# Performance work log

Measured on AMD Instinct MI355X. Metric: run time of the kernel, lower is better.

## Reference

```python
import jax, jax.numpy as jnp
from jax import lax

D_MODEL = 1024
BATCH = 2
SEQ = 8192
DEPTH = 2

CTX_LEN = 256
GRID_W = 64
ROPE_THETA = 10000.0
NORM_EPS = 1e-6

RET_HEADS = 4
RET_DK = 32
RET_DV = 64
RET_CHUNK = 128
RET_WIDTH = RET_HEADS * RET_DV
MLA_HEADS = 8
MLA_Q_RANK = 384
MLA_KV_RANK = 256
MLA_NOPE = 64
MLA_ROPE = 32
MLA_DV = 64
MLA_SCALE = (MLA_NOPE + MLA_ROPE) ** -0.5
ATTN_BLOCK = 128
MLA_WIDTH = MLA_HEADS * MLA_DV
POOL_WINDOWS = (2, 4, 8, 16)
POOL_GROUP = 64
POOL_WIDTH = 4 * POOL_GROUP

MIX_WIDTH = RET_WIDTH + MLA_WIDTH + POOL_WIDTH
IN_SECTIONS = (RET_HEADS * RET_DK, RET_HEADS * RET_DK, RET_WIDTH, RET_WIDTH,
               MLA_Q_RANK, MLA_KV_RANK, MLA_ROPE, POOL_WIDTH)
IN_WIDTH = 2 * RET_HEADS * RET_DK + 2 * RET_WIDTH + MLA_Q_RANK + MLA_KV_RANK + MLA_ROPE + POOL_WIDTH

D_FF = 2816
CONV_WIDTH = 3


def rms_norm(x, g):
    xf = x.astype(jnp.float32)
    y = xf * lax.rsqrt(jnp.mean(xf * xf, axis=-1, keepdims=True) + NORM_EPS)
    return (y * g.astype(jnp.float32)).astype(x.dtype)


def modulate(h, shift, scale):
    return h * (1.0 + scale) + shift


def split_in_proj(p):
    offs = []
    acc = 0
    for s in IN_SECTIONS[:-1]:
        acc += s
        offs.append(acc)
    return jnp.split(p, offs, axis=-1)


def split_heads(t, n_heads):
    B, T, _ = t.shape
    return t.reshape(B, T, n_heads, -1).transpose(0, 2, 1, 3)


def merge_heads(t):
    B, H, T, d = t.shape
    return t.transpose(0, 2, 1, 3).reshape(B, T, H * d)


def axial_rope_tables(rows, rot_dim):
    row = jnp.repeat(jnp.arange(rows, dtype=jnp.float32), GRID_W)
    col = jnp.tile(jnp.arange(GRID_W, dtype=jnp.float32), rows)
    n_freq = rot_dim // 4
    inv = ROPE_THETA ** (-jnp.arange(n_freq, dtype=jnp.float32) / n_freq)
    ang = jnp.concatenate([row[:, None] * inv, col[:, None] * inv], axis=-1)
    return jnp.cos(ang), jnp.sin(ang)


def apply_rope(x, cos, sin):
    xf = x.astype(jnp.float32)
    h = xf.shape[-1] // 2
    x1, x2 = xf[..., :h], xf[..., h:]
    return jnp.concatenate([x1 * cos - x2 * sin, x2 * cos + x1 * sin], axis=-1).astype(x.dtype)


def retention_chunkwise(q, k, v, log_g, s0, include_diag):
    B, H, T, _ = q.shape
    dv = v.shape[-1]
    n = T // RET_CHUNK
    idx = jnp.arange(RET_CHUNK, dtype=jnp.float32)
    diff = idx[:, None] - idx[None, :]
    mask = diff >= (0.0 if include_diag else 1.0)
    dmat = jnp.where(mask, jnp.exp(log_g[:, None, None] * jnp.maximum(diff, 0.0)), 0.0)
    q_dec = jnp.exp(log_g[:, None] * (idx + 1.0))[:, :, None]
    k_dec = jnp.exp(log_g[:, None] * (RET_CHUNK - 1.0 - idx))[:, :, None]
    c_dec = jnp.exp(log_g * RET_CHUNK)[:, None, None]

    def chunks(t):
        return jnp.moveaxis(t.reshape(B, H, n, RET_CHUNK, t.shape[-1]), 2, 0)

    def step(s, inp):
        qi, ki, vi = inp
        a = jnp.einsum('bhqd,bhkd->bhqk', qi, ki) * dmat
        o = jnp.einsum('bhqk,bhkv->bhqv', a, vi) + jnp.einsum('bhqd,bhdv->bhqv', qi * q_dec, s)
        s = s * c_dec + jnp.einsum('bhkd,bhkv->bhdv', ki * k_dec, vi)
        return s, o

    _, o = lax.scan(step, s0, (chunks(q), chunks(k), chunks(v)))
    return jnp.moveaxis(o, 0, 2).reshape(B, H, T, dv)


def retention_mixer(lat, ctx, decay_f, decay_b, cos, sin, with_ctx_out):
    log_gf = jax.nn.log_sigmoid(decay_f.astype(jnp.float32))
    log_gb = jax.nn.log_sigmoid(decay_b.astype(jnp.float32))

    def ret_q(q, rotate):
        q = split_heads(q, RET_HEADS).astype(jnp.float32)
        return apply_rope(q, cos, sin) if rotate else q

    def ret_kv(k, v, rotate):
        k = split_heads(k, RET_HEADS).astype(jnp.float32) * (RET_DK ** -0.5)
        if rotate:
            k = apply_rope(k, cos, sin)
        return k, split_heads(v, RET_HEADS).astype(jnp.float32)

    def bidir(q, k, v, s_f, s_b):
        fwd = retention_chunkwise(q, k, v, log_gf, s_f, True)
        bwd = retention_chunkwise(jnp.flip(q, 2), jnp.flip(k, 2), jnp.flip(v, 2), log_gb, s_b, False)
        return fwd + jnp.flip(bwd, 2)

    def finish(o, g):
        o = o * lax.rsqrt(jnp.mean(o * o, axis=-1, keepdims=True) + NORM_EPS)
        return (merge_heads(o) * jax.nn.silu(g.astype(jnp.float32))).astype(g.dtype)

    kc, vc = ret_kv(ctx[1], ctx[2], False)
    tc = kc.shape[2]
    m = jnp.arange(tc, dtype=jnp.float32)
    s_f = jnp.einsum('bhmd,bhme->bhde', kc * jnp.exp(log_gf[:, None] * (tc - 1.0 - m))[:, :, None], vc)
    s_b = jnp.einsum('bhmd,bhme->bhde', kc * jnp.exp(log_gb[:, None] * m)[:, :, None], vc)

    ql = ret_q(lat[0], True)
    kl, vl = ret_kv(lat[1], lat[2], True)
    y_lat = finish(bidir(ql, kl, vl, s_f, s_b), lat[3])
    y_ctx = None
    if with_ctx_out:
        z = jnp.zeros_like(s_f)
        y_ctx = finish(bidir(ret_q(ctx[0], False), kc, vc, z, z), ctx[3])
    return y_lat, y_ctx


def mla_attend(qn, qr, kn, kr, v):
    s = jnp.einsum('bhqd,bhkd->bhqk', qn, kn) + jnp.einsum('bhqr,bkr->bhqk', qr, kr)
    p = jax.nn.softmax(s.astype(jnp.float32) * MLA_SCALE, axis=-1)
    return jnp.einsum('bhqk,bhkd->bhqd', p.astype(v.dtype), v)


def mla_mixer(lat, ctx, q_norm_g, w_uq, kv_norm_g, w_ukv, cos, sin, with_ctx_out):

    def queries(cq, rotate):
        B, T, _ = cq.shape
        q = (rms_norm(cq, q_norm_g) @ w_uq).reshape(B, T, MLA_HEADS, MLA_NOPE + MLA_ROPE).transpose(0, 2, 1, 3)
        qn, qr = q[..., :MLA_NOPE], q[..., MLA_NOPE:]
        return qn, (apply_rope(qr, cos, sin) if rotate else qr)

    def keys_values(ckv, kr, rotate):
        B, T, _ = ckv.shape
        kv = (rms_norm(ckv, kv_norm_g) @ w_ukv).reshape(B, T, MLA_HEADS, MLA_NOPE + MLA_DV).transpose(0, 2, 1, 3)
        kr = apply_rope(kr, cos, sin) if rotate else kr
        return kv[..., :MLA_NOPE], kr, kv[..., MLA_NOPE:]

    kn_c, kr_c, v_c = keys_values(ctx[1], ctx[2], False)
    kn_l, kr_l, v_l = keys_values(lat[1], lat[2], True)
    kn = jnp.concatenate([kn_c, kn_l], axis=2)
    kr = jnp.concatenate([kr_c, kr_l], axis=1)
    v = jnp.concatenate([v_c, v_l], axis=2)

    qn, qr = queries(lat[0], True)
    B, H, T, _ = qn.shape
    nb = T // ATTN_BLOCK

    def blocks(t):
        return jnp.moveaxis(t.reshape(B, H, nb, ATTN_BLOCK, t.shape[-1]), 2, 0)

    o = lax.map(lambda qb: mla_attend(qb[0], qb[1], kn, kr, v), (blocks(qn), blocks(qr)))
    y_lat = merge_heads(jnp.moveaxis(o, 0, 2).reshape(B, H, T, MLA_DV))
    y_ctx = None
    if with_ctx_out:
        qn_c, qr_c = queries(ctx[0], False)
        y_ctx = merge_heads(mla_attend(qn_c, qr_c, kn_c, kr_c, v_c))
    return y_lat, y_ctx


def pool_mixer(x, pool_w, pool_scale):
    B, T, _ = x.shape
    xf = x.astype(jnp.float32)
    cs = jnp.pad(jnp.cumsum(xf, axis=1), ((0, 0), (1, 0), (0, 0)))
    t = jnp.arange(T)
    parts = []
    for gi, w in enumerate(POOL_WINDOWS):
        sl = slice(gi * POOL_GROUP, (gi + 1) * POOL_GROUP)
        lo = jnp.clip(t - w // 2, 0, T)
        hi = jnp.clip(t + w - w // 2, 0, T)
        csg = cs[:, :, sl]
        mean = (csg[:, hi] - csg[:, lo]) / (hi - lo).astype(jnp.float32)[None, :, None]
        parts.append(mean - xf[:, :, sl])
    d = jnp.stack(parts, axis=2)
    y = jnp.einsum('btgc,gcd->btgd', d, pool_w.astype(jnp.float32)).reshape(B, T, POOL_WIDTH)
    return (y * pool_scale.astype(jnp.float32)).astype(x.dtype)


def conv_ffn(h, w_up, conv_w, conv_b, w_down):
    u = h @ w_up
    up = jnp.pad(u, ((0, 0), (1, 1), (0, 0)))
    u = up[:, :-2] * conv_w[0] + up[:, 1:-1] * conv_w[1] + up[:, 2:] * conv_w[2] + conv_b
    a, b = jnp.split(u, 2, axis=-1)
    return (jax.nn.silu(a) * b) @ w_down


def trunk_layer(x, xc, mod, mod_c, norm1_g, w_in, ret_decay_f, ret_decay_b, mla_q_norm_g, w_uq,
                mla_kv_norm_g, w_ukv, pool_w, pool_scale, w_out, norm2_g, w_up, conv_w, conv_b, w_down,
                cos_r, sin_r, cos_m, sin_m, with_ctx_out):
    sh1, sc1, g1, sh2, sc2, g2 = jnp.split(mod, 6, axis=-1)
    sh1c, sc1c, g1c, sh2c, sc2c, g2c = jnp.split(mod_c, 6, axis=-1)
    p = split_in_proj(modulate(rms_norm(x, norm1_g), sh1, sc1) @ w_in)
    pc = split_in_proj(modulate(rms_norm(xc, norm1_g), sh1c, sc1c) @ w_in)

    y_ret, y_ret_c = retention_mixer((p[0], p[1], p[2], p[3]), (pc[0], pc[1], pc[2], pc[3]),
                                     ret_decay_f, ret_decay_b, cos_r, sin_r, with_ctx_out)
    y_mla, y_mla_c = mla_mixer((p[4], p[5], p[6]), (pc[4], pc[5], pc[6]), mla_q_norm_g, w_uq,
                               mla_kv_norm_g, w_ukv, cos_m, sin_m, with_ctx_out)
    y_pool = pool_mixer(p[7], pool_w, pool_scale)

    x = x + g1 * (jnp.concatenate([y_ret, y_mla, y_pool], axis=-1) @ w_out)
    x = x + g2 * conv_ffn(modulate(rms_norm(x, norm2_g), sh2, sc2), w_up, conv_w, conv_b, w_down)
    if with_ctx_out:
        y_pool_c = pool_mixer(pc[7], pool_w, pool_scale)
        xc = xc + g1c * (jnp.concatenate([y_ret_c, y_mla_c, y_pool_c], axis=-1) @ w_out)
        xc = xc + g2c * conv_ffn(modulate(rms_norm(xc, norm2_g), sh2c, sc2c), w_up, conv_w, conv_b, w_down)
    return x, xc


def setup_inputs(seed: int = 0) -> dict:
    key = jax.random.key(seed)
    ks = jax.random.split(key, 24)
    f32 = jnp.float32
    L = DEPTH

    def nrm(k, shape, scale):
        return jax.random.normal(k, shape, f32) * scale

    def gain(k, shape):
        return 1.0 + 0.02 * jax.random.normal(k, shape, f32)

    heads = jnp.arange(RET_HEADS, dtype=f32)
    decay_logit = jnp.log(jnp.exp2(5.0 + heads) - 1.0)
    return {
        'x': nrm(ks[0], (BATCH, SEQ, D_MODEL), 1.0),
        'c': nrm(ks[1], (BATCH, D_MODEL), 1.0),
        'ctx': nrm(ks[2], (BATCH, CTX_LEN, D_MODEL), 1.0),
        'c_ctx': nrm(ks[3], (D_MODEL,), 1.0),
        'w_mod': nrm(ks[4], (L, D_MODEL, 6 * D_MODEL), 0.5 * D_MODEL ** -0.5),
        'b_mod': nrm(ks[5], (L, 6 * D_MODEL), 0.01),
        'norm1_g': gain(ks[6], (L, D_MODEL)),
        'w_in': nrm(ks[7], (L, D_MODEL, IN_WIDTH), D_MODEL ** -0.5),
        'ret_decay_f': decay_logit + nrm(ks[8], (L, RET_HEADS), 0.1),
        'ret_decay_b': decay_logit + nrm(ks[9], (L, RET_HEADS), 0.1),
        'mla_q_norm_g': gain(ks[10], (L, MLA_Q_RANK)),
        'w_uq': nrm(ks[11], (L, MLA_Q_RANK, MLA_HEADS * (MLA_NOPE + MLA_ROPE)), MLA_Q_RANK ** -0.5),
        'mla_kv_norm_g': gain(ks[12], (L, MLA_KV_RANK)),
# ... rest of the reference not shown
```

## Files before the change

### kernel.hip

```cpp
#include <hip/hip_runtime.h>
#include <hip/hip_cooperative_groups.h>
#include <cstdio>
#include <cstdint>
namespace cg = cooperative_groups;

#ifndef MK_MULTI
#define MK_MULTI 0
#endif

namespace pg8 {
#define PG8_LAS __attribute__((address_space(3)))
typedef unsigned short bf16_t;
typedef short bf16x8 __attribute__((ext_vector_type(8)));
typedef float f32x4 __attribute__((ext_vector_type(4)));
typedef unsigned u32x4 __attribute__((ext_vector_type(4)));
constexpr int BM = 256, BK = 64, HALF = 128, HTB = HALF * BK * 2  , STAGE_BYTES = 8 * HTB, NXCD = 8, WGM = 8;

__host__ __device__ __forceinline__ int lds_byte(int r, int c) { const int st = (r >> 4) * 2 + (c >> 5), rr = r & 15, cc = c & 31, ob = rr * 64 + cc * 2; return st * 1024 + (ob ^ (((ob >> 9) & 1) << 5)); }
__host__ __device__ __forceinline__ void stage_rc(int b, int& R, int& C) { const int st = b / 1024, sb = b % 1024, swz = sb ^ (((sb >> 9) & 1) << 5); R = (st >> 1) * 16 + swz / 64; C = (st & 1) * 32 + (swz % 64) / 2; }
__host__ __device__ __forceinline__ int perm32(int rho) { const int n = rho >> 4, i = rho & 15; return 8 * (i >> 2) + 4 * n + (i & 3); }

struct Unit { int pm, pn; };
struct Gemm { const bf16_t* A; const bf16_t* Bt; int M, N, K, lda, ldb; };

struct StaticOrder {
    int nM, nN, nwg, G, c, skip;
    __host__ __device__ void init(int M, int N, int G_, int c_, int skip_ = 0) { nM = M / BM; nN = N / BM; nwg = nM * nN; G = G_; c = c_; skip = skip_; }
    __host__ __device__ bool next(int i, Unit& u) const {
        const long L = (long)i * G + c; if (L >= nwg) return false;
        int wgid = (int)L; { const int q = nwg / NXCD, r = nwg % NXCD, xcd = wgid % NXCD, off = wgid / NXCD; wgid = (xcd < r ? xcd * (q + 1) : r * (q + 1) + (xcd - r) * q) + off; }
        const int nig = WGM * nN, gid = wgid / nig, fm = gid * WGM, gsz = (nM - fm) < WGM ? (nM - fm) : WGM;
        u.pm = fm + ((wgid % nig) % gsz); u.pn = (wgid % nig) / gsz; if (skip) u.pm += 1 + (u.pm >= 32 ? 1 : 0); return true;
    }
    __device__ __forceinline__ void a_ready(const Unit&) const {}
    __device__ __forceinline__ void done(const Unit&) const {}
};

__device__ __forceinline__ unsigned cvt_pk_bf16(float lo, float hi) { unsigned r; asm volatile("v_cvt_pk_bf16_f32 %0, %1, %2" : "=v"(r) : "v"(lo), "v"(hi)); return r; }

struct EpiStore {
    static constexpr bool PERM = true, AFTER_DRAIN = false;
    bf16_t* O; int ldc; int ncols; float scale;
    __device__ __forceinline__ void operator()(const f32x4 (&acc)[2][2][4][2], const Unit& u, int wr, int wc, int fr, int fq) const {
        const int row0 = u.pm * BM + wr * 64 + fr; const int col0 = u.pn * BM + wc * 32 + 8 * fq;
#pragma unroll
        for (int ai = 0; ai < 2; ++ai)
#pragma unroll
            for (int m = 0; m < 4; ++m) { bf16_t* rowp = O + (size_t)(row0 + ai * HALF + m * 16) * ldc + col0;
#pragma unroll
                for (int bj = 0; bj < 2; ++bj) { if (col0 + bj * HALF < ncols) {
                    f32x4 v0 = acc[ai][bj][m][0] * scale, v1 = acc[ai][bj][m][1] * scale;
                    u32x4 w; w.x = cvt_pk_bf16(v0[0], v0[1]); w.y = cvt_pk_bf16(v0[2], v0[3]); w.z = cvt_pk_bf16(v1[0], v1[1]); w.w = cvt_pk_bf16(v1[2], v1[3]);
                    *(u32x4*)(rowp + bj * HALF) = w; } } }
    }
};
struct EpiResid {
    static constexpr bool PERM = false, AFTER_DRAIN = false;
    float* X; const float* gate; int row_tile0;
    __device__ __forceinline__ void operator()(const f32x4 (&acc)[2][2][4][2], const Unit& u, int wr, int wc, int fr, int fq) const {
        const int tpm = u.pm + row_tile0; const int bb = tpm / 33, jj = tpm - bb * 33; const float* gv = gate + (jj == 0 ? 2 : bb) * 6144;
        const int col0 = u.pn * BM + wc * 32 + 4 * fq;
#pragma unroll
        for (int ai = 0; ai < 2; ++ai)
#pragma unroll
            for (int m = 0; m < 4; ++m) { float* rowp = X + (size_t)(tpm * BM + ai * HALF + wr * 64 + m * 16 + fr) * 1024 + col0;
#pragma unroll
                for (int bj = 0; bj < 2; ++bj) {
#pragma unroll
                    for (int n = 0; n < 2; ++n) { f32x4* q = (f32x4*)(rowp + bj * HALF + n * 16); const f32x4 gq = *(const f32x4*)(gv + col0 + bj * HALF + n * 16); f32x4 xv = *q; xv = xv + gq * acc[ai][bj][m][n]; *q = xv; }
                    asm volatile("" ::: "memory"); } }
    }
};

template <class Epi, class Sched, bool ALIGN_EPI = false, bool SP2 = false>
__device__ __forceinline__ void gemm_phase(PG8_LAS unsigned char* lds, const Gemm g, const Sched& S, const Epi& E) {
    int tid = threadIdx.x; asm volatile("" : "+v"(tid));
    const int wid = __builtin_amdgcn_readfirstlane(tid >> 6), lane = tid & 63, wr = wid >> 2, wc = wid & 3, fr = lane & 15, fq = lane >> 4;
    int K = g.K; asm volatile("" : "+s"(K));
    const int nt = K / BK;
    unsigned voffA[2], voffB[2];
#pragma unroll
    for (int i = 0; i < 2; ++i) { int R, C; stage_rc(tid * 16 + i * 8192, R, C); const int Rb = Epi::PERM ? ((R & ~31) + perm32(R & 31)) : R;
        voffA[i] = (unsigned)(R * g.lda + C) * 2u; voffB[i] = (unsigned)(Rb * g.ldb + C) * 2u; }
    const size_t kstep = (size_t)(BK * 2);
    const size_t hstepA = (size_t)HALF * g.lda * 2, hstepB = (size_t)HALF * g.ldb * 2;
    const size_t tstepA = 2 * hstepA, tstepB = 2 * hstepB;
    const unsigned ldsw = (unsigned)wid * 1024u;
    const int aoff = lds_byte(wr * 64 + fr, fq * 8), boff = lds_byte(wc * 32 + fr, fq * 8);
#define PG8_SA(b, h) (((b) * 2 + (h)) * HTB)
#define PG8_SB(b, h) ((4 + (b) * 2 + (h)) * HTB)
#define PG8_STAGE(bufoff, gbase, voff) do { _Pragma("unroll") for (int _i = 0; _i < 2; ++_i) \
        __builtin_amdgcn_global_load_lds((const unsigned*)((const char*)(gbase) + (voff)[_i]), (PG8_LAS unsigned*)(lds + (bufoff) + ldsw + _i * 8192), 16, 0, 0); } while (0)
#define PG8_LDA(dst, b, h) do { _Pragma("unroll") for (int m = 0; m < 4; ++m) _Pragma("unroll") for (int k = 0; k < 2; ++k) dst[m][k] = *(const PG8_LAS bf16x8*)(lds + PG8_SA(b, h) + aoff + m * 2048 + k * 1024); } while (0)
#define PG8_LDB(dst, b, h) do { _Pragma("unroll") for (int n = 0; n < 2; ++n) _Pragma("unroll") for (int k = 0; k < 2; ++k) dst[n][k] = *(const PG8_LAS bf16x8*)(lds + PG8_SB(b, h) + boff + n * 2048 + k * 1024); } while (0)
#define PG8_MMA(ai, bj, At, Bt) do { __builtin_amdgcn_s_setprio(1); _Pragma("unroll") for (int m = 0; m < 4; ++m) _Pragma("unroll") for (int n = 0; n < 2; ++n) _Pragma("unroll") for (int k = 0; k < 2; ++k) \
        acc[ai][bj][m][n] = __builtin_amdgcn_mfma_f32_16x16x32_bf16(Bt[n][k], At[m][k], acc[ai][bj][m][n], 0, 0, 0); __builtin_amdgcn_s_setprio(0); } while (0)
#define PG8_WAIT_V(n) asm volatile("s_waitcnt vmcnt(" #n ")" ::: "memory")
#define PG8_WAIT_L(n) asm volatile("s_waitcnt lgkmcnt(" #n ")" ::: "memory")
#define PG8_BAR __builtin_amdgcn_s_barrier()
#define PG8_SCHED __builtin_amdgcn_sched_barrier(0)
    Unit cur, nxt; int ui = 0;
    if (!S.next(0, cur)) return;
    f32x4 acc[2][2][4][2];
#pragma unroll
    for (int a = 0; a < 2; ++a)
#pragma unroll
        for (int b = 0; b < 2; ++b)
#pragma unroll
            for (int m = 0; m < 4; ++m)
#pragma unroll
                for (int n = 0; n < 2; ++n) acc[a][b][m][n] = (f32x4){0.f, 0.f, 0.f, 0.f};
    bf16x8 At[4][2], B0[2][2], B1[2][2];
    const char* cA = (const char*)g.A + (size_t)cur.pm * tstepA; const char* cB = (const char*)g.Bt + (size_t)cur.pn * tstepB;
    S.a_ready(cur);
    if constexpr (SP2) {
        PG8_STAGE(PG8_SB(0, 0), cB, voffB); PG8_STAGE(PG8_SB(0, 1), cB + hstepB, voffB); PG8_STAGE(PG8_SA(0, 0), cA, voffA); PG8_STAGE(PG8_SA(0, 1), cA + hstepA, voffA);
        if (wr == 1) PG8_BAR;
        PG8_WAIT_V(2); PG8_BAR;
        PG8_STAGE(PG8_SB(1, 0), cB + kstep, voffB); PG8_STAGE(PG8_SA(1, 0), cA + kstep, voffA); PG8_STAGE(PG8_SB(1, 1), cB + hstepB + kstep, voffB);
        PG8_WAIT_V(6); PG8_BAR;
    } else {
        PG8_STAGE(PG8_SB(0, 0), cB, voffB); PG8_STAGE(PG8_SA(0, 0), cA, voffA); PG8_STAGE(PG8_SB(0, 1), cB + hstepB, voffB); PG8_STAGE(PG8_SA(0, 1), cA + hstepA, voffA);
// ... 36 lines not shown
            PG8_LDA(At, 1, 1); PG8_STAGE(PG8_SA(1, 0), a3, voffA);
            PG8_BAR; PG8_WAIT_L(0); PG8_MMA(1, 0, At, B0); PG8_BAR; PG8_SCHED;
            PG8_STAGE(PG8_SB(1, 1), b3 + hstepB, voffB);
            PG8_WAIT_V(6); PG8_BAR; PG8_MMA(1, 1, At, B1); PG8_BAR;
            }
        }
        if constexpr (ALIGN_EPI) { if (wr == 0) PG8_BAR; }
        if constexpr (!Epi::AFTER_DRAIN) { E(acc, cur, wr, wc, fr, fq); S.done(cur); }
        if (!has_next) break;
#pragma unroll
        for (int a = 0; a < 2; ++a)
#pragma unroll
            for (int b = 0; b < 2; ++b)
#pragma unroll
                for (int m = 0; m < 4; ++m)
#pragma unroll
                    for (int n = 0; n < 2; ++n) acc[a][b][m][n] = (f32x4){0.f, 0.f, 0.f, 0.f};
        cur = nxt; cA = nA; cB = nB; ++ui;
        if constexpr (ALIGN_EPI) { if (wr == 1) PG8_BAR; }
    }
    PG8_WAIT_V(0);
    if constexpr (!ALIGN_EPI) { if (wr == 0) PG8_BAR; }
    PG8_BAR;
    if constexpr (Epi::AFTER_DRAIN) { E.fused(acc, cur, wr, wc, fr, fq, lds, wid, lane); S.done(cur); }
#undef PG8_SA
#undef PG8_SB
#undef PG8_STAGE
#undef PG8_LDA
#undef PG8_LDB
#undef PG8_MMA
#undef PG8_WAIT_V
#undef PG8_WAIT_L
#undef PG8_BAR
#undef PG8_SCHED
}
}

#define DEV __device__ __forceinline__
#define LAS __attribute__((address_space(3)))
typedef unsigned short bf16_t;
typedef short bf16x8 __attribute__((ext_vector_type(8)));
typedef float f32x4 __attribute__((ext_vector_type(4)));
typedef float f32x2 __attribute__((ext_vector_type(2)));
typedef float f32x16 __attribute__((ext_vector_type(16)));
typedef unsigned u32x4 __attribute__((ext_vector_type(4)));
typedef unsigned u32x2 __attribute__((ext_vector_type(2)));

constexpr int R = 16896, RB = 8448, NCTX = 256, TL = 8192, DM = 1024, INW = 1696, DFF = 2816, HFF = 1408;
constexpr int NWG_T = 512;
constexpr float EPS = 1e-6f;
constexpr int LDS_BYTES = 147456;
constexpr size_t OFF_X = 0, OFF_HN = 69206016, OFF_W = 103809024, OFF_MOD = 152174592, OFF_ROPE = 152436736, OFF_OV = 153485312;
constexpr size_t OV_Q = 0, OV_KN = 25952256, OV_VT = 43253760, OV_SLOC = 60555264, OV_SIN = 69206016, OV_U = 0;
constexpr size_t WS_NEED = 250000128 + 16384;
constexpr size_t W_IN = 0, W_UQ = 1835008, W_KN = 2129920, W_V = 2260992, W_OUT = 2392064, W_UP = 3440640, W_DN = 9207808, W_LAYER = 12091392;

struct Params {
    const float *x, *c, *ctx, *c_ctx, *w_mod, *b_mod, *norm1_g, *w_in, *ret_decay_f, *ret_decay_b, *mla_q_norm_g, *w_uq, *mla_kv_norm_g, *w_ukv,
        *pool_w, *pool_scale, *w_out, *norm2_g, *w_up, *conv_w, *conv_b, *w_down, *final_norm_g;
    float* out; unsigned char* ws; int ph_lo, ph_hi;
};

DEV int otid() { int t = threadIdx.x; asm volatile("" : "+v"(t)); return t; }
DEV float bf2f(unsigned short x) { return __uint_as_float((unsigned)x << 16); }
DEV unsigned f2bf(float f) { unsigned u = __float_as_uint(f); return (u + 0x7fffu + ((u >> 16) & 1u)) >> 16; }
DEV unsigned pk2(float lo, float hi) { return f2bf(lo) | (f2bf(hi) << 16); }
DEV float wave_sum(float v) {
#pragma unroll
    for (int o = 1; o < 64; o <<= 1) v += __shfl_xor(v, o);
    return v;
}
DEV float siluf(float x) { return x / (1.0f + __expf(-x)); }
DEV int crow(int r, int hi) { return (r & 3) + 8 * (r >> 2) + 4 * hi; }
DEV bf16x8 pack8(float a0, float a1, float a2, float a3, float a4, float a5, float a6, float a7) {
    u32x4 w; w.x = pg8::cvt_pk_bf16(a0, a1); w.y = pg8::cvt_pk_bf16(a2, a3); w.z = pg8::cvt_pk_bf16(a4, a5); w.w = pg8::cvt_pk_bf16(a6, a7);
    return __builtin_bit_cast(bf16x8, w);
}
DEV int row_mi(int r) { const int b = r / RB; const int s = r - b * RB; return s < NCTX ? 2 : b; }

DEV void transpose_item(const float* W, int K, int Nsrc, bf16_t* WT, int n0, int cs, int k0, float* scr, int lane) {
#pragma unroll
    for (int i = 0; i < 32; ++i) { const int kk = 2 * i + (lane >> 5); scr[kk * 33 + (lane & 31)] = cs >= 0 ? W[(size_t)(k0 + kk) * Nsrc + cs + (lane & 31)] : 0.f; }
    asm volatile("s_waitcnt lgkmcnt(0)" ::: "memory");
    const int c = lane & 7;
#pragma unroll
    for (int j = 0; j < 4; ++j) { const int n = (lane >> 3) + 8 * j; const float* s = scr + (8 * c) * 33 + n;
        u32x4 o; o.x = pk2(s[0 * 33], s[1 * 33]); o.y = pk2(s[2 * 33], s[3 * 33]); o.z = pk2(s[4 * 33], s[5 * 33]); o.w = pk2(s[6 * 33], s[7 * 33]);
        *(u32x4*)(WT + (size_t)(n0 + n) * K + k0 + 8 * c) = o; }
    asm volatile("s_waitcnt lgkmcnt(0)" ::: "memory");
}
DEV int map_in(int n0) { return n0 < 1440 ? n0 : (n0 < INW ? -2 : -1); }
DEV int map_kn(int n0) { return (n0 >> 6) * 128 + (n0 & 63); }
DEV int map_v(int n0) { return (n0 >> 6) * 128 + 64 + (n0 & 63); }
DEV int map_up(int n0) { const int hf = n0 / DFF, w = n0 - hf * DFF; return w < HFF ? hf * HFF + w : DFF + hf * HFF + (w - HFF); }

DEV void phase_prep(const Params& p, unsigned char* lds) {
    const int tid = otid(), lane = tid & 63, wid = tid >> 6;
    unsigned char* ws = p.ws;
    { f32x2* rope = (f32x2*)(ws + OFF_ROPE);
      for (int idx = blockIdx.x * NWG_T + tid; idx < TL * 16; idx += gridDim.x * NWG_T) { const int t = idx >> 4, i = idx & 15; const int pos = i < 8 ? (t >> 6) : (t & 63);
          const float inv = exp2f(-(float)(i & 7) * 0.125f * 13.287712379549449f); const float ang = (float)pos * inv; f32x2 cs; cs.x = __cosf(ang); cs.y = __sinf(ang); rope[idx] = cs; } }
    { float* scv = (float*)lds;
      float* red = scv + 3 * 1024;
      for (int i = tid; i < 3 * 1024; i += NWG_T) { const int v = i >> 10, k = i & 1023; const float cv = v < 2 ? p.c[v * 1024 + k] : p.c_ctx[k]; scv[i] = siluf(cv); }
      __syncthreads();
      float* modv = (float*)(ws + OFF_MOD);
      for (int it = blockIdx.x; it < 192; it += gridDim.x) { const int l = it / 96, col0 = (it % 96) * 64;
          const float* wm = p.w_mod + (size_t)l * 1024 * 6144 + col0 + lane; float a0 = 0.f, a1 = 0.f, a2 = 0.f;
#pragma unroll 16
          for (int k = wid * 128; k < wid * 128 + 128; ++k) { const float w = wm[(size_t)k * 6144]; a0 += scv[k] * w; a1 += scv[1024 + k] * w; a2 += scv[2048 + k] * w; }
          red[(wid * 3 + 0) * 64 + lane] = a0; red[(wid * 3 + 1) * 64 + lane] = a1; red[(wid * 3 + 2) * 64 + lane] = a2;
          __syncthreads();
          if (tid < 192) { const int v = tid >> 6, cl = tid & 63; float s = 0.f;
#pragma unroll
              for (int w = 0; w < 8; ++w) s += red[(w * 3 + v) * 64 + cl];
              modv[((size_t)l * 3 + v) * 6144 + col0 + cl] = s + p.b_mod[l * 6144 + col0 + cl]; }
          __syncthreads(); }
    }
    { float* scr = (float*)(lds + 32768 + wid * 8704);
      const int gw = blockIdx.x * 8 + wid, NGW = gridDim.x * 8;
      constexpr int I_IN = 16 * 56, I_UQ = 6 * 24, I_KN = 4 * 16, I_V = 4 * 16, I_OUT = 16 * 32, I_UP = 16 * 176, I_DN = 44 * 32, I_L = I_IN + I_UQ + I_KN + I_V + I_OUT + I_UP + I_DN;
      for (int it = gw; it < 2 * I_L; it += NGW) { const int l = it / I_L; int r = it - l * I_L; bf16_t* wl = (bf16_t*)(ws + OFF_W) + (size_t)l * W_LAYER;
          const float* src; int K, Nsrc, nbn, mp; size_t doff;
          if (r < I_IN) { src = p.w_in + (size_t)l * 1024 * INW; K = 1024; Nsrc = INW; nbn = 56; mp = 1; doff = W_IN; }
          else if ((r -= I_IN) < I_UQ) { src = p.w_uq + (size_t)l * 384 * 768; K = 384; Nsrc = 768; nbn = 24; mp = 0; doff = W_UQ; }
          else if ((r -= I_UQ) < I_KN) { src = p.w_ukv + (size_t)l * 256 * 1024; K = 256; Nsrc = 1024; nbn = 16; mp = 2; doff = W_KN; }
          else if ((r -= I_KN) < I_V) { src = p.w_ukv + (size_t)l * 256 * 1024; K = 256; Nsrc = 1024; nbn = 16; mp = 3; doff = W_V; }
          else if ((r -= I_V) < I_OUT) { src = p.w_out + (size_t)l * 1024 * 1024; K = 1024; Nsrc = 1024; nbn = 32; mp = 0; doff = W_OUT; }
          else if ((r -= I_OUT) < I_UP) { src = p.w_up + (size_t)l * 1024 * 5632; K = 1024; Nsrc = 5632; nbn = 176; mp = 4; doff = W_UP; }
          else { r -= I_UP; src = p.w_down + (size_t)l * DFF * 1024; K = DFF; Nsrc = 1024; nbn = 32; mp = 0; doff = W_DN; }
          const int kb = r / nbn, nb = r - kb * nbn, n0 = nb * 32;
          const int cs = mp == 0 ? n0 : mp == 1 ? map_in(n0) : mp == 2 ? map_kn(n0) : mp == 3 ? map_v(n0) : map_up(n0);
          if (cs != -2) transpose_item(src, K, Nsrc, wl + doff, n0, cs, kb * 64, scr, lane); }
    }
    { for (int idx = blockIdx.x * NWG_T + tid; idx < 2 * 1024 * 256; idx += gridDim.x * NWG_T) { const int n = idx & 255, k = (idx >> 8) & 1023, l = idx >> 18; const int g = n >> 6, d = n & 63;
          const float* wr = p.w_in + ((size_t)l * 1024 + k) * INW + 1440 + g * 64; const float* pw = p.pool_w + ((size_t)(l * 4 + g) * 64) * 64 + d; float s = 0.f;
#pragma unroll 8
          for (int c = 0; c < 64; ++c) s += wr[c] * pw[c * 64];
          ((bf16_t*)(ws + OFF_W) + (size_t)l * W_LAYER + W_IN)[(size_t)(1440 + n) * 1024 + k] = (bf16_t)f2bf(s * p.pool_scale[l * 256 + n]); } }
}

DEV void phase_norm(const Params& p, int l, int which, bool first) {
    const int tid = otid(); const int lane = tid & 63, wid = tid >> 6; const int gw = blockIdx.x * 8 + wid, NGW = gridDim.x * 8;
    float* X = (float*)(p.ws + OFF_X); bf16_t* HN = (bf16_t*)(p.ws + OFF_HN);
    const float* modv = (const float*)(p.ws + OFF_MOD) + (size_t)l * 3 * 6144;
    const float* g = (which == 0 ? p.norm1_g : p.norm2_g) + l * 1024;
    for (int r = gw; r < R; r += NGW) {
        const int b = r / RB, s = r - b * RB; const int mi = s < NCTX ? 2 : b;
        const float* src = first ? (s < NCTX ? p.ctx + ((size_t)b * NCTX + s) * 1024 : p.x + ((size_t)b * TL + (s - NCTX)) * 1024) : X + (size_t)r * 1024;
        const f32x4* xr = (const f32x4*)src + lane; f32x4 v[4]; float ss = 0.f;
#pragma unroll
        for (int j = 0; j < 4; ++j) { v[j] = xr[64 * j]; ss += (v[j].x * v[j].x + v[j].y * v[j].y) + (v[j].z * v[j].z + v[j].w * v[j].w); }
        if (first) { f32x4* xo = (f32x4*)(X + (size_t)r * 1024) + lane;
#pragma unroll
            for (int j = 0; j < 4; ++j) xo[64 * j] = v[j]; }
        const float rs = rsqrtf(wave_sum(ss) * (1.f / 1024.f) + EPS);
        const float* mv = modv + mi * 6144 + (which == 0 ? 0 : 3072);
        u32x2* o8 = (u32x2*)(HN + (size_t)r * 1024) + lane;
#pragma unroll
        for (int j = 0; j < 4; ++j) { const f32x4 gg = ((const f32x4*)g)[lane + 64 * j], sh = ((const f32x4*)mv)[lane + 64 * j], sc = ((const f32x4*)(mv + 1024))[lane + 64 * j];
            const f32x4 y = v[j] * rs * gg; const f32x4 h = y * (sc + 1.0f) + sh; u32x2 w; w.x = pk2(h.x, h.y); w.y = pk2(h.z, h.w); o8[64 * j] = w; }
    }
}
DEV void phase_final(const Params& p) {
    const int tid = otid(); const int lane = tid & 63, wid = tid >> 6; const int gw = blockIdx.x * 8 + wid, NGW = gridDim.x * 8;
    const float* X = (const float*)(p.ws + OFF_X);
    for (int q = gw; q < 2 * TL; q += NGW) { const int b = q / TL, t = q - b * TL; const int r = b * RB + NCTX + t;
        const f32x4* xr = (const f32x4*)(X + (size_t)r * 1024) + lane; f32x4 v[4]; float ss = 0.f;
#pragma unroll
        for (int j = 0; j < 4; ++j) { v[j] = xr[64 * j]; ss += (v[j].x * v[j].x + v[j].y * v[j].y) + (v[j].z * v[j].z + v[j].w * v[j].w); }
        const float rs = rsqrtf(wave_sum(ss) * (1.f / 1024.f) + EPS);
        f32x4* o = (f32x4*)(p.out + (size_t)q * 1024) + lane;
#pragma unroll
        for (int j = 0; j < 4; ++j) { const f32x4 gg = ((const f32x4*)p.final_norm_g)[lane + 64 * j]; o[64 * j] = v[j] * rs * gg; } }
}

DEV void phase_rowwise(const Params& p, int l) {
    const int tid = otid(); const int lane = tid & 63, wid = tid >> 6; const int gw = blockIdx.x * 8 + wid, NGW = gridDim.x * 8;
    bf16_t* P = (bf16_t*)p.out; const f32x2* rope = (const f32x2*)(p.ws + OFF_ROPE);
    const float* qg = p.mla_q_norm_g + l * 384; const float* kg = p.mla_kv_norm_g + l * 256;
    for (int r = gw; r < R; r += NGW) {
        bf16_t* pr = P + (size_t)r * INW; const int b = r / RB, s = r - b * RB;
        { unsigned* q2 = (unsigned*)(pr + 768) + lane; unsigned w[3]; float ss = 0.f;
#pragma unroll
          for (int j = 0; j < 3; ++j) { w[j] = q2[64 * j]; const float a = bf2f(w[j] & 0xffff), c2 = bf2f(w[j] >> 16); ss += a * a + c2 * c2; }
          const float rs = rsqrtf(wave_sum(ss) * (1.f / 384.f) + EPS);
#pragma unroll
          for (int j = 0; j < 3; ++j) { const int c0 = 2 * (lane + 64 * j); q2[64 * j] = pk2(bf2f(w[j] & 0xffff) * rs * qg[c0], bf2f(w[j] >> 16) * rs * qg[c0 + 1]); } }
        { u32x2* k4 = (u32x2*)(pr + 1152) + lane; const u32x2 w = *k4;
          const float a0 = bf2f(w.x & 0xffff), a1 = bf2f(w.x >> 16), a2 = bf2f(w.y & 0xffff), a3 = bf2f(w.y >> 16);
          const float rs = rsqrtf(wave_sum((a0 * a0 + a1 * a1) + (a2 * a2 + a3 * a3)) * (1.f / 256.f) + EPS);
          const f32x4 gg = ((const f32x4*)kg)[lane]; u32x2 o; o.x = pk2(a0 * rs * gg.x, a1 * rs * gg.y); o.y = pk2(a2 * rs * gg.z, a3 * rs * gg.w); *k4 = o; }
        if (s >= NCTX && lane < 16) { const f32x2 cs = rope[(s - NCTX) * 16 + lane];
          const float x1 = bf2f(pr[1408 + lane]), x2 = bf2f(pr[1408 + 16 + lane]);
          pr[1408 + lane] = (bf16_t)f2bf(x1 * cs.x - x2 * cs.y); pr[1408 + 16 + lane] = (bf16_t)f2bf(x2 * cs.x + x1 * cs.y); }
    }
}

DEV void phase_pool(const Params& p) {
    const int tid = otid(); const bf16_t* P = (const bf16_t*)p.out; bf16_t* MIX = (bf16_t*)(p.ws + OFF_HN);
    for (int idx = blockIdx.x * NWG_T + tid; idx < R * 32; idx += gridDim.x * NWG_T) { const int r = idx >> 5, cg = idx & 31; const int half = 1 << (cg >> 3);
        const int b = r / RB, s = r - b * RB; const int seq0 = s < NCTX ? b * RB : b * RB + NCTX; const int T = s < NCTX ? NCTX : TL; const int t = r - seq0;
        const int lo = max(t - half, 0), hi = min(t + half, T); float sum[8];
#pragma unroll
        for (int j = 0; j < 8; ++j) sum[j] = 0.f;
        const bf16_t* base = P + (size_t)seq0 * INW + 1440 + cg * 8;
// ... 316 lines not shown
    __syncthreads();
    if (threadIdx.x == 0) {
        unsigned* bar = b.bar;
        __builtin_amdgcn_s_waitcnt(0);
        unsigned nloc = b.st[0], nx = b.st[1];
        if (nloc == 0u) { xcd_barrier_complete(bar, b.x, nloc, nx); b.st[0] = nloc; b.st[1] = nx; }
        const unsigned old = xb_add(&bar[XB_XSUB(b.x)], 1u);
        const unsigned gen = old / nloc;
        if (old + 1u == (gen + 1u) * nloc) {
            __builtin_amdgcn_fence(__ATOMIC_RELEASE, "agent");
            asm volatile("s_waitcnt vmcnt(0)" ::: "memory");
            const unsigned og = xb_add(&bar[XB_TOP], 1u);
            const unsigned tg = og / nx;
            if (og + 1u == (tg + 1u) * nx) xb_add(&bar[XB_TOPGEN], 1u);
            else XB_SPIN(xb_ld(&bar[XB_TOPGEN]) == tg, bar);
            __builtin_amdgcn_fence(__ATOMIC_ACQUIRE, "agent");
            xb_add(&bar[XB_XGEN(b.x)], 1u);
            asm volatile("s_waitcnt vmcnt(0)" ::: "memory");
        } else {
            XB_SPIN(xb_ld(&bar[XB_XGEN(b.x)]) == gen, bar);
            __builtin_amdgcn_fence(__ATOMIC_ACQUIRE, "agent");
            asm volatile("s_waitcnt vmcnt(0)" ::: "memory");
        }
    }
    __syncthreads();
}


constexpr size_t OFF_CTL = 250000128; constexpr int CTL_BYTES = 16384;
#if defined(__HIP_DEVICE_COMPILE__)
#define KP() const __attribute__((address_space(4))) Params* kp_ = (const __attribute__((address_space(4))) Params*)__builtin_amdgcn_kernarg_segment_ptr(); asm volatile("" : "+s"(kp_)); const Params p = *kp_; \
    bf16_t* HN = (bf16_t*)(p.ws + OFF_HN); bf16_t* P = (bf16_t*)p.out; float* X = (float*)(p.ws + OFF_X); (void)HN; (void)P; (void)X
#else
#define KP() const Params p = p_arg; bf16_t* HN = (bf16_t*)(p.ws + OFF_HN); bf16_t* P = (bf16_t*)p.out; float* X = (float*)(p.ws + OFF_X); (void)HN; (void)P; (void)X
#endif
#define WL() const bf16_t* wl = (const bf16_t*)(p.ws + OFF_W) + (size_t)l * W_LAYER; const float* modv = (const float*)(p.ws + OFF_MOD) + (size_t)l * 3 * 6144; (void)wl; (void)modv
#ifndef DUPM
#define DUPM 0
#endif
#define REP(bit) for (int rep_ = 0; rep_ < (((DUPM) >> (bit)) & 1) + 1; ++rep_)
constexpr int PH_PER_LAYER = 12, N_PHASES = 2 + 2 * PH_PER_LAYER;
__global__ void __launch_bounds__(512, 2) mk_fwd(Params p_arg) {
    extern __shared__ __attribute__((aligned(16))) unsigned char lds[];
    cg::grid_group grid = cg::this_grid();
    const int G = gridDim.x, bx = blockIdx.x; const int vcu = (G % 8 == 0) ? (bx % 8) * (G / 8) + bx / 8 : bx;
    LAS unsigned char* ldsl = (LAS unsigned char*)lds;
    const int ph_lo = p_arg.ph_lo, ph_hi = p_arg.ph_hi;
    volatile LAS unsigned* misc = (volatile LAS unsigned*)(ldsl + (LDS_BYTES - 64));
    { const int t0_ = otid(); if (t0_ < 16) misc[t0_] = 0u; }
    __syncthreads();
    if (ph_hi - ph_lo > 1) (void)xcd_barrier_post((unsigned*)(p_arg.ws + OFF_CTL), misc);
    for (int ph = ph_lo; ph < ph_hi; ++ph) {
        if (ph == 0) { KP(); REP(9) { phase_prep(p, lds); __syncthreads(); } }
        else if (ph == N_PHASES - 1) { KP(); REP(0) phase_final(p);
#if (DUPM >> 10) & 1
            for (int i = 0; i < 20; ++i) grid.sync();
#endif
        }
        else {
            const int l = (ph - 1) / PH_PER_LAYER, sp = (ph - 1) % PH_PER_LAYER;
            if (sp == 0) { KP(); REP(0) phase_norm(p, l, 0, l == 0); }
            else if (sp == 1) { KP(); WL(); REP(1) { __syncthreads();
                pg8::Gemm g{HN, wl + W_IN, R, 1792, 1024, 1024, 1024}; pg8::StaticOrder S; S.init(R, 1792, G, bx);
                pg8::EpiStore E{P, INW, INW, 1.0f};
                pg8::gemm_phase<pg8::EpiStore, pg8::StaticOrder, true, true>(ldsl, g, S, E); } }
            else if (sp == 2) { KP(); phase_rowwise(p, l); __syncthreads();
                REP(2) phase_pool(p);
                REP(3) for (int it = bx; it < 528; it += G) states_item(p, l, lds, it); }
            else if (sp == 3) { KP(); WL(); REP(4) { __syncthreads();
                { pg8::Gemm g{P + 768, wl + W_UQ, R, 768, 384, INW, 384}; pg8::StaticOrder S; S.init(R, 768, G, bx);
                  pg8::EpiStore E{(bf16_t*)(p.ws + OFF_OV + OV_Q), 768, 768, 0.14724444f};
                  pg8::gemm_phase<pg8::EpiStore, pg8::StaticOrder, true, true>(ldsl, g, S, E); }
                __syncthreads();
                { pg8::Gemm g{P + 1152, wl + W_KN, R, 512, 256, INW, 256}; pg8::StaticOrder S; S.init(R, 512, G, (bx + 58) % G);
                  pg8::EpiStore E{(bf16_t*)(p.ws + OFF_OV + OV_KN), 512, 512, 1.0f};
                  pg8::gemm_phase<pg8::EpiStore, pg8::StaticOrder, true, true>(ldsl, g, S, E); }
                __syncthreads();
                { pg8::Gemm g{wl + W_V, P + 1152, 512, R, 256, 256, INW}; pg8::StaticOrder S; S.init(512, R, G, (bx + 182) % G);
                  pg8::EpiStore E{(bf16_t*)(p.ws + OFF_OV + OV_VT), R, R, 1.0f};
                  pg8::gemm_phase<pg8::EpiStore, pg8::StaticOrder, true, true>(ldsl, g, S, E); }
                if (bx >= G - 64) scan_threads(p, l, (bx - (G - 64)) * NWG_T + otid()); } }
            else if (sp == 4) { KP();
                REP(5) for (int u = vcu; u < (l == 0 ? 528 : 512); u += G) attn_unit(p, lds, u);
                REP(6) for (int u = G - 1 - bx; u < (l == 0 ? 264 : 256); u += G) retout_unit(p, l, lds, l == 0 ? u : u + 4 * (u >> 7) + 4); }
            else if (sp == 5) { KP(); WL(); __syncthreads();
                pg8::Gemm g{HN, wl + W_OUT, R, 1024, 1024, 1024, 1024}; pg8::StaticOrder S; S.init(l == 1 ? 16384 : R, 1024, G, bx, l == 1 ? 1 : 0);
                pg8::EpiResid E{X, modv + 2048, 0};
                pg8::gemm_phase<pg8::EpiResid, pg8::StaticOrder, true, true>(ldsl, g, S, E); }
            else if (sp == 6) { KP(); REP(0) phase_norm(p, l, 1, false); }
            else if (sp == 7 || sp == 9 || sp == 11) { KP(); WL();
                __syncthreads();
                if (sp >= 9) { const int hf = sp == 9 ? 0 : 1;
                    pg8::Gemm g{P, wl + W_DN + hf * HFF, R, 1024, HFF, HFF, DFF}; pg8::StaticOrder S; S.init(l == 1 ? 16384 : R, 1024, G, bx, l == 1 ? 1 : 0);
                    pg8::EpiResid E{X, modv + 5120, 0};
                    pg8::gemm_phase<pg8::EpiResid, pg8::StaticOrder, true, true>(ldsl, g, S, E); __syncthreads(); }
                if (sp <= 9) REP(7) { __syncthreads(); const int hf = sp == 7 ? 0 : 1;
                    pg8::Gemm g{HN, wl + W_UP + (size_t)hf * DFF * 1024, R, DFF, 1024, 1024, 1024}; pg8::StaticOrder S; S.init(l == 1 ? 16384 : R, DFF, G, (bx + (sp == 9 && l == 0 ? 8 : 0)) % G, l == 1 ? 1 : 0);
                    pg8::EpiStore E{(bf16_t*)(p.ws + OFF_OV + OV_U), DFF, DFF, 1.0f};
                    pg8::gemm_phase<pg8::EpiStore, pg8::StaticOrder, true, true>(ldsl, g, S, E); } }
            else if (sp == 8) { KP(); REP(8) phase_convact(p, l, 0); }
            else if (sp == 10) { KP(); REP(8) phase_convact(p, l, 1); }
        }
        if (ph + 1 < ph_hi) {
            if (ph == ph_lo) grid.sync();
            else { KP(); XcdBarrier b; b.bar = (unsigned*)(p.ws + OFF_CTL); b.x = xb_xcc_id(); b.st = misc; xcd_barrier(b); }
        }
    }
}

extern "C" void kernel_launch(void* const* d_in, const int* in_sizes, int n_in, void* d_out, int out_size, void* d_ws, size_t ws_size, hipStream_t stream) {
    static int grid = 0;
    if (grid == 0) {
        if (n_in != 23 || ws_size < WS_NEED) { fprintf(stderr, "kernel_launch: unexpected problem (n_in %d, ws %zu, need %zu)\n", n_in, ws_size, (size_t)WS_NEED); grid = -1; return; }
        int dev = 0, cus = 0, per_cu = 0;
        hipGetDevice(&dev); hipDeviceGetAttribute(&cus, hipDeviceAttributeMultiprocessorCount, dev);
        if (hipFuncSetAttribute((const void*)mk_fwd, hipFuncAttributeMaxDynamicSharedMemorySize, LDS_BYTES) != hipSuccess) { fprintf(stderr, "kernel_launch: hipFuncSetAttribute failed\n"); grid = -1; return; }
        if (hipOccupancyMaxActiveBlocksPerMultiprocessor(&per_cu, (const void*)mk_fwd, 512, LDS_BYTES) != hipSuccess || per_cu < 1) { fprintf(stderr, "kernel_launch: occupancy query says %d\n", per_cu); per_cu = 1; }
        (void)hipGetLastError();
        grid = cus * per_cu; if (grid > 256) grid = 256;
        fprintf(stderr, "kernel_launch: grid %d (cus %d, per_cu %d)\n", grid, cus, per_cu);
    }
    if (grid < 0) return;
    Params p{};
    const float** pp = (const float**)&p;
    for (int i = 0; i < 23; ++i) pp[i] = (const float*)d_in[i];
    p.out = (float*)d_out; p.ws = (unsigned char*)d_ws;
#if MK_MULTI
    for (int ph = 0; ph < N_PHASES; ++ph) { p.ph_lo = ph; p.ph_hi = ph + 1; void* args[] = {&p};
        hipError_t e = hipLaunchCooperativeKernel((void*)mk_fwd, dim3(grid), dim3(512), args, LDS_BYTES, stream);
        if (e != hipSuccess) { fprintf(stderr, "launch %d failed: %s\n", ph, hipGetErrorString(e)); break; } }
#else
    if (hipMemsetAsync((char*)d_ws + OFF_CTL, 0, CTL_BYTES, stream) != hipSuccess) { fprintf(stderr, "kernel_launch: memset of the barrier words failed\n"); return; }
    p.ph_lo = 0; p.ph_hi = N_PHASES; void* args[] = {&p};
    hipError_t e = hipLaunchCooperativeKernel((void*)mk_fwd, dim3(grid), dim3(512), args, LDS_BYTES, stream);
    if (e != hipSuccess) fprintf(stderr, "cooperative launch failed: %s (grid %d)\n", hipGetErrorString(e), grid);
#endif
}
```

Measured before the change: 2.596 ms.

## Split context-row GEMM tiles into split-K partials reduced in the following norm phase

The context-token row tiles of the out-projection and down-projection GEMMs are removed from the main tile schedule. Instead, 32 workgroups compute them as four K-slices that write fp32 partial sums to a new workspace buffer. The next RMSNorm phase reduces the partials, applies the gate and adds the residual, which spreads the context work more evenly across the grid. This costs extra workspace and more global memory traffic for the partials. The start offset of the second up-projection is also retuned.

```diff
diff --git a/kernel.hip b/kernel.hip
--- a/kernel.hip
+++ b/kernel.hip
@@ -30,7 +30,7 @@
         const long L = (long)i * G + c; if (L >= nwg) return false;
         int wgid = (int)L; { const int q = nwg / NXCD, r = nwg % NXCD, xcd = wgid % NXCD, off = wgid / NXCD; wgid = (xcd < r ? xcd * (q + 1) : r * (q + 1) + (xcd - r) * q) + off; }
         const int nig = WGM * nN, gid = wgid / nig, fm = gid * WGM, gsz = (nM - fm) < WGM ? (nM - fm) : WGM;
-        u.pm = fm + ((wgid % nig) % gsz); u.pn = (wgid % nig) / gsz; if (skip) u.pm += 1 + (u.pm >= 32 ? 1 : 0); return true;
+        u.pm = fm + ((wgid % nig) % gsz); u.pn = (wgid % nig) / gsz; if (skip == 1) u.pm += 1 + (u.pm >= 32 ? 1 : 0); else if (skip == 2) u.pm *= 33; return true;
     }
     __device__ __forceinline__ void a_ready(const Unit&) const {}
     __device__ __forceinline__ void done(const Unit&) const {}
@@ -68,6 +68,22 @@
                 for (int bj = 0; bj < 2; ++bj) {
 #pragma unroll
                     for (int n = 0; n < 2; ++n) { f32x4* q = (f32x4*)(rowp + bj * HALF + n * 16); const f32x4 gq = *(const f32x4*)(gv + col0 + bj * HALF + n * 16); f32x4 xv = *q; xv = xv + gq * acc[ai][bj][m][n]; *q = xv; }
+                    asm volatile("" ::: "memory"); } }
+    }
+};
+struct EpiPart {
+    static constexpr bool PERM = false, AFTER_DRAIN = false;
+    float* out; int accum;
+    __device__ __forceinline__ void operator()(const f32x4 (&acc)[2][2][4][2], const Unit& u, int wr, int wc, int fr, int fq) const {
+        const int t = u.pm / 33; const int col0 = u.pn * BM + wc * 32 + 4 * fq;
+#pragma unroll
+        for (int ai = 0; ai < 2; ++ai)
+#pragma unroll
+            for (int m = 0; m < 4; ++m) { float* rowp = out + (size_t)(t * BM + ai * HALF + wr * 64 + m * 16 + fr) * 1024 + col0;
+#pragma unroll
+                for (int bj = 0; bj < 2; ++bj) {
+#pragma unroll
+                    for (int n = 0; n < 2; ++n) { f32x4* q = (f32x4*)(rowp + bj * HALF + n * 16); f32x4 v = acc[ai][bj][m][n]; if (accum) v = v + *q; *q = v; }
                     asm volatile("" ::: "memory"); } }
     }
 };
@@ -210,7 +226,8 @@
 constexpr int LDS_BYTES = 147456;
 constexpr size_t OFF_X = 0, OFF_HN = 69206016, OFF_W = 103809024, OFF_MOD = 152174592, OFF_ROPE = 152436736, OFF_OV = 153485312;
 constexpr size_t OV_Q = 0, OV_KN = 25952256, OV_VT = 43253760, OV_SLOC = 60555264, OV_SIN = 69206016, OV_U = 0;
-constexpr size_t WS_NEED = 250000128 + 16384;
+constexpr size_t OFF_PART = 250100224;
+constexpr size_t WS_NEED = OFF_PART + 8388608;
 constexpr size_t W_IN = 0, W_UQ = 1835008, W_KN = 2129920, W_V = 2260992, W_OUT = 2392064, W_UP = 3440640, W_DN = 9207808, W_LAYER = 12091392;
 
 struct Params {
@@ -298,7 +315,7 @@
           ((bf16_t*)(ws + OFF_W) + (size_t)l * W_LAYER + W_IN)[(size_t)(1440 + n) * 1024 + k] = (bf16_t)f2bf(s * p.pool_scale[l * 256 + n]); } }
 }
 
-DEV void phase_norm(const Params& p, int l, int which, bool first) {
+DEV void phase_norm(const Params& p, int l, int which, bool first, const float* pgate) {
     const int tid = otid(); const int lane = tid & 63, wid = tid >> 6; const int gw = blockIdx.x * 8 + wid, NGW = gridDim.x * 8;
     float* X = (float*)(p.ws + OFF_X); bf16_t* HN = (bf16_t*)(p.ws + OFF_HN);
     const float* modv = (const float*)(p.ws + OFF_MOD) + (size_t)l * 3 * 6144;
@@ -309,7 +326,13 @@
         const f32x4* xr = (const f32x4*)src + lane; f32x4 v[4]; float ss = 0.f;
 #pragma unroll
         for (int j = 0; j < 4; ++j) { v[j] = xr[64 * j]; ss += (v[j].x * v[j].x + v[j].y * v[j].y) + (v[j].z * v[j].z + v[j].w * v[j].w); }
-        if (first) { f32x4* xo = (f32x4*)(X + (size_t)r * 1024) + lane;
+        if (pgate != nullptr && s < NCTX) { const float* PART = (const float*)(p.ws + OFF_PART) + (size_t)(b * NCTX + s) * 1024; ss = 0.f;
+#pragma unroll
+            for (int j = 0; j < 4; ++j) { const f32x4 gq = ((const f32x4*)pgate)[lane + 64 * j]; f32x4 a = ((const f32x4*)PART)[lane + 64 * j];
+#pragma unroll
+                for (int q = 1; q < 4; ++q) a = a + ((const f32x4*)(PART + (size_t)q * 524288))[lane + 64 * j];
+                v[j] = v[j] + gq * a; ss += (v[j].x * v[j].x + v[j].y * v[j].y) + (v[j].z * v[j].z + v[j].w * v[j].w); } }
+        if (first || (pgate != nullptr && s < NCTX)) { f32x4* xo = (f32x4*)(X + (size_t)r * 1024) + lane;
 #pragma unroll
             for (int j = 0; j < 4; ++j) xo[64 * j] = v[j]; }
         const float rs = rsqrtf(wave_sum(ss) * (1.f / 1024.f) + EPS);
@@ -732,14 +755,14 @@
     if (ph_hi - ph_lo > 1) (void)xcd_barrier_post((unsigned*)(p_arg.ws + OFF_CTL), misc);
     for (int ph = ph_lo; ph < ph_hi; ++ph) {
         if (ph == 0) { KP(); REP(9) { phase_prep(p, lds); __syncthreads(); } }
-        else if (ph == N_PHASES - 1) { KP(); REP(0) phase_final(p);
+        else if (ph == N_PHASES - 1) { KP(); phase_final(p);
 #if (DUPM >> 10) & 1
             for (int i = 0; i < 20; ++i) grid.sync();
 #endif
         }
         else {
             const int l = (ph - 1) / PH_PER_LAYER, sp = (ph - 1) % PH_PER_LAYER;
-            if (sp == 0) { KP(); REP(0) phase_norm(p, l, 0, l == 0); }
+            if (sp == 0) { KP(); phase_norm(p, l, 0, l == 0, l == 1 ? (const float*)(p.ws + OFF_MOD) + 2 * 6144 + 5120 : nullptr); }
             else if (sp == 1) { KP(); WL(); REP(1) { __syncthreads();
                 pg8::Gemm g{HN, wl + W_IN, R, 1792, 1024, 1024, 1024}; pg8::StaticOrder S; S.init(R, 1792, G, bx);
                 pg8::EpiStore E{P, INW, INW, 1.0f};
@@ -764,18 +787,26 @@
                 REP(5) for (int u = vcu; u < (l == 0 ? 528 : 512); u += G) attn_unit(p, lds, u);
                 REP(6) for (int u = G - 1 - bx; u < (l == 0 ? 264 : 256); u += G) retout_unit(p, l, lds, l == 0 ? u : u + 4 * (u >> 7) + 4); }
             else if (sp == 5) { KP(); WL(); __syncthreads();
-                pg8::Gemm g{HN, wl + W_OUT, R, 1024, 1024, 1024, 1024}; pg8::StaticOrder S; S.init(l == 1 ? 16384 : R, 1024, G, bx, l == 1 ? 1 : 0);
-                pg8::EpiResid E{X, modv + 2048, 0};
-                pg8::gemm_phase<pg8::EpiResid, pg8::StaticOrder, true, true>(ldsl, g, S, E); }
-            else if (sp == 6) { KP(); REP(0) phase_norm(p, l, 1, false); }
+                { pg8::Gemm g{HN, wl + W_OUT, R, 1024, 1024, 1024, 1024}; pg8::StaticOrder S; S.init(16384, 1024, G, bx, 1);
+                  pg8::EpiResid E{X, modv + 2048, 0};
+                  pg8::gemm_phase<pg8::EpiResid, pg8::StaticOrder, true, true>(ldsl, g, S, E); }
+                if (l == 0 && bx < 32) { __syncthreads(); const int q = bx >> 3;
+                  pg8::Gemm g{HN + q * 256, wl + W_OUT + q * 256, 512, 1024, 256, 1024, 1024}; pg8::StaticOrder S; S.init(512, 1024, G, bx & 7, 2);
+                  pg8::EpiPart E{(float*)(p.ws + OFF_PART) + (size_t)q * 524288, 0};
+                  pg8::gemm_phase<pg8::EpiPart, pg8::StaticOrder, true, true>(ldsl, g, S, E); } }
+            else if (sp == 6) { KP(); WL(); phase_norm(p, l, 1, false, l == 0 ? modv + 2 * 6144 + 2048 : nullptr); }
             else if (sp == 7 || sp == 9 || sp == 11) { KP(); WL();
                 __syncthreads();
                 if (sp >= 9) { const int hf = sp == 9 ? 0 : 1;
-                    pg8::Gemm g{P, wl + W_DN + hf * HFF, R, 1024, HFF, HFF, DFF}; pg8::StaticOrder S; S.init(l == 1 ? 16384 : R, 1024, G, bx, l == 1 ? 1 : 0);
-                    pg8::EpiResid E{X, modv + 5120, 0};
-                    pg8::gemm_phase<pg8::EpiResid, pg8::StaticOrder, true, true>(ldsl, g, S, E); __syncthreads(); }
+                    { pg8::Gemm g{P, wl + W_DN + hf * HFF, R, 1024, HFF, HFF, DFF}; pg8::StaticOrder S; S.init(16384, 1024, G, bx, 1);
+                      pg8::EpiResid E{X, modv + 5120, 0};
+                      pg8::gemm_phase<pg8::EpiResid, pg8::StaticOrder, true, true>(ldsl, g, S, E); __syncthreads(); }
+                    if (l == 0 && bx < 32) { const int q = bx >> 3; const int koff = q * 384, klen = q < 3 ? 384 : 256;
+                      pg8::Gemm g{P + koff, wl + W_DN + hf * HFF + koff, 512, 1024, klen, HFF, DFF}; pg8::StaticOrder S; S.init(512, 1024, G, bx & 7, 2);
+                      pg8::EpiPart E{(float*)(p.ws + OFF_PART) + (size_t)q * 524288, hf};
+                      pg8::gemm_phase<pg8::EpiPart, pg8::StaticOrder, true, true>(ldsl, g, S, E); __syncthreads(); } }
                 if (sp <= 9) REP(7) { __syncthreads(); const int hf = sp == 7 ? 0 : 1;
-                    pg8::Gemm g{HN, wl + W_UP + (size_t)hf * DFF * 1024, R, DFF, 1024, 1024, 1024}; pg8::StaticOrder S; S.init(l == 1 ? 16384 : R, DFF, G, (bx + (sp == 9 && l == 0 ? 8 : 0)) % G, l == 1 ? 1 : 0);
+                    pg8::Gemm g{HN, wl + W_UP + (size_t)hf * DFF * 1024, R, DFF, 1024, 1024, 1024}; pg8::StaticOrder S; S.init(l == 1 ? 16384 : R, DFF, G, (bx + (sp == 9 && l == 0 ? 214 : 0)) % G, l == 1 ? 1 : 0);
                     pg8::EpiStore E{(bf16_t*)(p.ws + OFF_OV + OV_U), DFF, DFF, 1.0f};
                     pg8::gemm_phase<pg8::EpiStore, pg8::StaticOrder, true, true>(ldsl, g, S, E); } }
             else if (sp == 8) { KP(); REP(8) phase_convact(p, l, 0); }
```

Result: faster. 2.543 ms (-2.0%).
